# Performance work log

Hardware: AMD Instinct MI355X
Metric: run time of the kernel (lower is better)

The kernel has to match this reference:

```python
"""Two-layer interleaved hybrid decoder trunk with adaLN conditioning and macaron SwiGLU.

Layer i uses token mixer (i mod 2) alone:
  mixer 0 = DSA-style sparse attention (lightning indexer, per-query top-k key selection,
            attention over the GATHERED keys, NoPE, per-head QK RMS-norm, GQA),
  mixer 1 = RWKV-7 time mixing (token shift, data-dependent decay, generalised delta-rule
            vector-valued state update, per-head GroupNorm, bonus term, low-rank gate).
Every layer:  h += 1/2 * gate1 * FFN_a(mod1(rms(h)))
              h += gate2 * Mixer(mod2(rms(h)))
              h += 1/2 * gate3 * FFN_b(mod3(rms(h)))
with shift/scale/gate from an adaLN projection of the per-sequence conditioning vector c.

Inputs:  x (BATCH, SEQ, D_MODEL), c (BATCH, D_MODEL), plus parameters.
Output:  (BATCH, SEQ, D_MODEL).
"""
import jax, jax.numpy as jnp
from jax import lax
import numpy as np

D_MODEL = 1024
BATCH = 8
SEQ = 4096
DEPTH = 2

N_MIXERS = 2
N_A_LAYERS = (DEPTH + 1) // 2
N_B_LAYERS = DEPTH // 2

N_HEADS = 16
HEAD_DIM = 64
N_KV_HEADS = 4
GROUP = N_HEADS // N_KV_HEADS
IDX_HEADS = 8
IDX_DIM = 64
TOPK_MAX = 256
Q_BLOCK = 128
Q_W = N_HEADS * HEAD_DIM
KV_W = N_KV_HEADS * HEAD_DIM
IQ_W = IDX_HEADS * IDX_DIM
DSA_WIDTHS = (Q_W, KV_W, KV_W, IQ_W, IDX_DIM, IDX_HEADS)
DSA_IN = sum(DSA_WIDTHS)
DSA_SPLITS = tuple(int(s) for s in np.cumsum(DSA_WIDTHS)[:-1])

RWKV_HEAD = 64
RWKV_HEADS = D_MODEL // RWKV_HEAD
DECAY_LORA = 64
AAA_LORA = 64
GATE_LORA = 160
GN_EPS = 64e-5

D_FF = 2816
N_MOD = 9
RMS_EPS = 1e-6


def rms(x):
    xf = x.astype(jnp.float32)
    return (xf * lax.rsqrt(jnp.mean(xf * xf, axis=-1, keepdims=True) + RMS_EPS)).astype(x.dtype)


def modulate(h, shift, scale):
    return rms(h) * (1 + scale[:, None, :]) + shift[:, None, :]


def swiglu(x, w_gu, w_down):
    gate, up = jnp.split(x @ w_gu, 2, axis=-1)
    return (jax.nn.silu(gate) * up) @ w_down


def dsa_mixer(x, w_in, q_norm, k_norm, ik_norm, w_out):
    B, S, _ = x.shape
    k_top = min(TOPK_MAX, S // 4)
    q, k, v, iq, ik, iw = jnp.split(x @ w_in, DSA_SPLITS, axis=-1)
    q = rms(q.reshape(B, S, N_KV_HEADS, GROUP, HEAD_DIM)) * q_norm
    k = rms(k.reshape(B, S, N_KV_HEADS, HEAD_DIM)) * k_norm
    v = v.reshape(B, S, N_KV_HEADS, HEAD_DIM)
    iq = iq.reshape(B, S, IDX_HEADS, IDX_DIM)
    ik = rms(ik) * ik_norm
    iw = iw * (IDX_HEADS ** -0.5 * IDX_DIM ** -0.5)
    nb = S // Q_BLOCK
    key_pos = jnp.arange(S)

    def to_blocks(a):
        return jnp.moveaxis(a.reshape(B, nb, Q_BLOCK, *a.shape[2:]), 1, 0)

    def block(args):
        qb, iqb, iwb, start = args
        qpos = start + jnp.arange(Q_BLOCK)
        rel = jax.nn.relu(jnp.einsum('bqhd,bsd->bqhs', iqb, ik))
        score = jnp.einsum('bqhs,bqh->bqs', rel, iwb).astype(jnp.float32)
        causal = key_pos[None, :] <= qpos[:, None]
        score = jnp.where(causal[None], score, -jnp.inf)
        _, sel = lax.top_k(score, k_top)
        valid = sel <= qpos[None, :, None]
        k_sel = jax.vmap(lambda kk, ii: kk[ii])(k, sel)
        v_sel = jax.vmap(lambda vv, ii: vv[ii])(v, sel)
        logits = jnp.einsum('bqhgd,bqkhd->bqhgk', qb, k_sel).astype(jnp.float32) * (HEAD_DIM ** -0.5)
        logits = jnp.where(valid[:, :, None, None, :], logits, -jnp.inf)
        p = jax.nn.softmax(logits, axis=-1).astype(v.dtype)
        return jnp.einsum('bqhgk,bqkhd->bqhgd', p, v_sel)

    starts = jnp.arange(nb, dtype=jnp.int32) * Q_BLOCK
    o = lax.map(block, (to_blocks(q), to_blocks(iq), to_blocks(iw), starts))
    o = jnp.moveaxis(o, 0, 1).reshape(B, S, Q_W)
    return o @ w_out


def rwkv7_mixer(x, mu, w_rkv, w0, w1, w2, a0, a1, a2, g1, g2, k_k, k_a, r_k, ln_w, ln_b, w_out):
    B, S, D = x.shape
    H, N = RWKV_HEADS, RWKV_HEAD
    f32 = jnp.float32
    xx = jnp.pad(x, ((0, 0), (1, 0), (0, 0)))[:, :-1] - x
    xrkv = x[None] + xx[None] * mu[:3, None, None, :]
    r, k, v = jnp.einsum('nbsd,nde->nbse', xrkv, w_rkv)
    xw = x + xx * mu[3]
    xa = x + xx * mu[4]
    xg = x + xx * mu[5]
    w_log = -jax.nn.softplus(-(w0 + jnp.tanh(xw @ w1) @ w2)) - 0.5
    decay = jnp.exp(-jnp.exp(w_log.astype(f32)))
    a = jax.nn.sigmoid(a0 + (xa @ a1) @ a2)
    g = jax.nn.sigmoid(xg @ g1) @ g2
    kk = (k * k_k).astype(f32).reshape(B, S, H, N)
    kk = kk / jnp.maximum(jnp.sqrt(jnp.sum(kk * kk, axis=-1, keepdims=True)), 1e-12)
    k = k * (1 + (a - 1) * k_a)
    rh = r.astype(f32).reshape(B, S, H, N)
    kh = k.astype(f32).reshape(B, S, H, N)
    vh = v.astype(f32).reshape(B, S, H, N)
    ah = a.astype(f32).reshape(B, S, H, N)
    wh = decay.reshape(B, S, H, N)
    bh = kk * ah

    def step(state, inp):
        r_t, w_t, k_t, v_t, kk_t, b_t = inp
        sa = jnp.einsum('bhvk,bhk->bhv', state, -kk_t)
        state = (state * w_t[:, :, None, :] + sa[..., None] * b_t[:, :, None, :]
                 + v_t[..., None] * k_t[:, :, None, :])
        return state, jnp.einsum('bhvk,bhk->bhv', state, r_t)

    tf = lambda t: jnp.moveaxis(t, 1, 0)
    state0 = jnp.zeros((B, H, N, N), f32)
    _, y = lax.scan(step, state0, (tf(rh), tf(wh), tf(kh), tf(vh), tf(kk), tf(bh)))
    y = jnp.moveaxis(y, 0, 1)
    mean = jnp.mean(y, axis=-1, keepdims=True)
    var = jnp.mean(jnp.square(y - mean), axis=-1, keepdims=True)
    yn = ((y - mean) * lax.rsqrt(var + GN_EPS)).reshape(B, S, D) * ln_w.astype(f32) + ln_b.astype(f32)
    bonus = (jnp.sum(rh * kh * r_k.astype(f32), axis=-1, keepdims=True) * vh).reshape(B, S, D)
    out = ((yn + bonus).astype(x.dtype)) * g
    return out @ w_out


def setup_inputs(seed: int = 0) -> dict:
    key = jax.random.key(seed)
    ks = jax.random.split(key, 32)
    f32 = jnp.float32
    D = D_MODEL

    def nrm(k, shape, fan_in, scale=1.0):
        return jax.random.normal(k, shape, f32) * (scale * fan_in ** -0.5)

    def near_one(k, shape):
        return 1.0 + 0.02 * jax.random.normal(k, shape, f32)

    return {
        "x": jax.random.normal(ks[0], (BATCH, SEQ, D), f32),
        "c": jax.random.normal(ks[1], (BATCH, D), f32),
        "ada_w": nrm(ks[2], (DEPTH, D, N_MOD * D), D, 0.5),
        "ada_b": 0.02 * jax.random.normal(ks[3], (DEPTH, N_MOD * D), f32),
        "ffn_w_gu": nrm(ks[4], (DEPTH, 2, D, 2 * D_FF), D),
        "ffn_w_down": nrm(ks[5], (DEPTH, 2, D_FF, D), D_FF),
        "dsa_w_in": nrm(ks[6], (N_A_LAYERS, D, DSA_IN), D),
        "dsa_q_norm": near_one(ks[7], (N_A_LAYERS, HEAD_DIM)),
        "dsa_k_norm": near_one(ks[8], (N_A_LAYERS, HEAD_DIM)),
        "dsa_ik_norm": near_one(ks[9], (N_A_LAYERS, IDX_DIM)),
        "dsa_w_out": nrm(ks[10], (N_A_LAYERS, Q_W, D), Q_W),
        "rwkv_mu": jax.random.uniform(ks[11], (N_B_LAYERS, 6, D), f32),
        "rwkv_w_rkv": nrm(ks[12], (N_B_LAYERS, 3, D, D), D),
        "rwkv_w0": jax.random.uniform(ks[13], (N_B_LAYERS, D), f32, -6.0, -1.0),
        "rwkv_w1": nrm(ks[14], (N_B_LAYERS, D, DECAY_LORA), D),
        "rwkv_w2": nrm(ks[15], (N_B_LAYERS, DECAY_LORA, D), DECAY_LORA, 0.1),
        "rwkv_a0": 0.1 * jax.random.normal(ks[16], (N_B_LAYERS, D), f32),
        "rwkv_a1": nrm(ks[17], (N_B_LAYERS, D, AAA_LORA), D),
        "rwkv_a2": nrm(ks[18], (N_B_LAYERS, AAA_LORA, D), AAA_LORA, 0.5),
        "rwkv_g1": nrm(ks[19], (N_B_LAYERS, D, GATE_LORA), D),
        "rwkv_g2": nrm(ks[20], (N_B_LAYERS, GATE_LORA, D), GATE_LORA),
        "rwkv_k_k": 0.85 + 0.02 * jax.random.normal(ks[21], (N_B_LAYERS, D), f32),
        "rwkv_k_a": near_one(ks[22], (N_B_LAYERS, D)),
        "rwkv_r_k": 0.1 * jax.random.normal(ks[23], (N_B_LAYERS, RWKV_HEADS, RWKV_HEAD), f32),
        "rwkv_ln_w": near_one(ks[24], (N_B_LAYERS, D)),
        "rwkv_ln_b": 0.02 * jax.random.normal(ks[25], (N_B_LAYERS, D), f32),
        "rwkv_w_out": nrm(ks[26], (N_B_LAYERS, D, D), D),
    }


def reference(x, c, ada_w, ada_b, ffn_w_gu, ffn_w_down, dsa_w_in, dsa_q_norm, dsa_k_norm,
              dsa_ik_norm, dsa_w_out, rwkv_mu, rwkv_w_rkv, rwkv_w0, rwkv_w1, rwkv_w2, rwkv_a0,
              rwkv_a1, rwkv_a2, rwkv_g1, rwkv_g2, rwkv_k_k, rwkv_k_a, rwkv_r_k, rwkv_ln_w,
              rwkv_ln_b, rwkv_w_out):
    h = x
    c_act = jax.nn.silu(c)
    for i in range(DEPTH):
        mod = c_act @ ada_w[i] + ada_b[i]
        sh1, sc1, gt1, sh2, sc2, gt2, sh3, sc3, gt3 = jnp.split(mod, N_MOD, axis=-1)
        h = h + 0.5 * gt1[:, None, :] * swiglu(modulate(h, sh1, sc1), ffn_w_gu[i, 0], ffn_w_down[i, 0])
        u = modulate(h, sh2, sc2)
        j = i // N_MIXERS
        if i % N_MIXERS == 0:
            m = dsa_mixer(u, dsa_w_in[j], dsa_q_norm[j], dsa_k_norm[j], dsa_ik_norm[j], dsa_w_out[j])
        else:
            m = rwkv7_mixer(u, rwkv_mu[j], rwkv_w_rkv[j], rwkv_w0[j], rwkv_w1[j], rwkv_w2[j],
                            rwkv_a0[j], rwkv_a1[j], rwkv_a2[j], rwkv_g1[j], rwkv_g2[j],
                            rwkv_k_k[j], rwkv_k_a[j], rwkv_r_k[j], rwkv_ln_w[j], rwkv_ln_b[j],
                            rwkv_w_out[j])
        h = h + gt2[:, None, :] * m
        h = h + 0.5 * gt3[:, None, :] * swiglu(modulate(h, sh3, sc3), ffn_w_gu[i, 1], ffn_w_down[i, 1])
    return h
```

## Files before the change

kernel.hip:

```cpp
#include <hip/hip_runtime.h>
#include <hip/hip_cooperative_groups.h>
#include <cstdio>
#include <cstdint>
namespace cg = cooperative_groups;
namespace pg8 {
#define PG8_LAS __attribute__((address_space(3)))
typedef unsigned short bf16_t;
typedef short bf16x8 __attribute__((ext_vector_type(8)));
typedef float f32x4 __attribute__((ext_vector_type(4)));
typedef unsigned u32x4 __attribute__((ext_vector_type(4)));
constexpr int BM = 256, BK = 64, HALF = 128, HTB = HALF * BK * 2  , STAGE_BYTES = 8 * HTB, NXCD = 8, WGM = 8;

__host__ __device__ __forceinline__ int lds_byte(int r, int c) { const int st = (r >> 4) * 2 + (c >> 5), rr = r & 15, cc = c & 31, ob = rr * 64 + cc * 2; return st * 1024 + (ob ^ (((ob >> 9) & 1) << 5)); }
__host__ __device__ __forceinline__ void stage_rc(int b, int& R, int& C) { const int st = b / 1024, sb = b % 1024, swz = sb ^ (((sb >> 9) & 1) << 5); R = (st >> 1) * 16 + swz / 64; C = (st & 1) * 32 + (swz % 64) / 2; }
__host__ __device__ __forceinline__ int perm32(int rho) { const int n = rho >> 4, i = rho & 15; return 8 * (i >> 2) + 4 * n + (i & 3); }

struct Unit { int pm, pn; };
struct Gemm { const bf16_t* A; const bf16_t* Bt; int M, N, K, lda; };

struct StaticOrder {
    int nM, nN, nwg, G, c;
    __host__ __device__ void init(int M, int N, int G_, int c_) { nM = M / BM; nN = N / BM; nwg = nM * nN; G = G_; c = c_; }
    __host__ __device__ bool next(int i, Unit& u) const {
        const long L = (long)i * G + c; if (L >= nwg) return false;
// ... 496 lines not shown
                    }
                    u32x4 w; w.x = cvt_pk_bf16(v0[0], v0[1]); w.y = cvt_pk_bf16(v0[2], v0[3]); w.z = cvt_pk_bf16(v1[0], v1[1]); w.w = cvt_pk_bf16(v1[2], v1[3]);
                    *(u32x4*)rowp = w; }
        }
    }
};
}

template <bool ALIGN = true, class Epi> __device__ __forceinline__ void run_gemm(unsigned char* lds, const bf16* A, int lda, const bf16* Bt, int Mrows, int N, int K, const Epi& E) {
    asm volatile("" : "+s"(A), "+s"(Bt), "+s"(K));
    pg8::Gemm g{A, Bt, Mrows, N, K, lda}; pg8::StaticOrder S; S.init(Mrows, N, (int)gridDim.x, (int)blockIdx.x);
    pg8::gemm_phase<Epi, pg8::StaticOrder, ALIGN, true>((PG8_LAS unsigned char*)lds, g, S, E);
}
#define XB_TMO      128
#define XB_XCNT(j)  (256  + 64 * (j))
#define XB_XSUB(j)  (1280 + 64 * (j))
#define XB_XGEN(j)  (2304 + 64 * (j))
#define XB_TOP      3328
#define XB_TOPGEN   3392
#define XCD_BAR_WORDS 3456
#define XB_SPIN_CAP (1u << 18)

__device__ __forceinline__ unsigned xb_ld(unsigned* p)              { return __hip_atomic_load(p, __ATOMIC_RELAXED, __HIP_MEMORY_SCOPE_AGENT); }
__device__ __forceinline__ unsigned xb_add(unsigned* p, unsigned v) { return __hip_atomic_fetch_add(p, v, __ATOMIC_RELAXED, __HIP_MEMORY_SCOPE_AGENT); }
__device__ __forceinline__ unsigned xb_xcc_id() { return (unsigned)__builtin_amdgcn_s_getreg((3 << 11) | 20) & 0xFu; }
#define XB_SPIN(cond, bar) do { unsigned _sp = 0; while (cond) { __builtin_amdgcn_s_sleep(1); \
    if ((++_sp & 255u) == 0u) { if (xb_ld(&(bar)[XB_TMO])) break; if (_sp > XB_SPIN_CAP) { atomicAdd(&(bar)[XB_TMO], 1u); break; } } } } while (0)

struct XcdBarrier {
    unsigned* bar; unsigned x;
    volatile LAS unsigned* st;
};

__device__ __forceinline__ XcdBarrier xcd_barrier_post(unsigned* bar, volatile LAS unsigned* st) {
    XcdBarrier b; b.bar = bar; b.x = xb_xcc_id(); b.st = st;
    if (threadIdx.x == 0) (void)xb_add(&bar[XB_XCNT(b.x)], 1u);
    return b;
}
__device__ __forceinline__ void xcd_barrier_complete(unsigned* bar, unsigned x, unsigned& nloc, unsigned& nx) {
    const unsigned G = gridDim.x * gridDim.y * gridDim.z;
    unsigned sum, cnt, mine, sp = 0u;
    for (;;) {
        sum = 0u; cnt = 0u; mine = 0u;
#pragma unroll
        for (unsigned j = 0; j < 16; ++j) { const unsigned c = xb_ld(&bar[XB_XCNT(j)]); sum += c; cnt += (c > 0u) ? 1u : 0u; mine = (j == x) ? c : mine; }
        if (sum == G) break;
        __builtin_amdgcn_s_sleep(1);
        if ((++sp & 255u) == 0u) { if (xb_ld(&bar[XB_TMO])) break; if (sp > XB_SPIN_CAP) { atomicAdd(&bar[XB_TMO], 1u); break; } }
    }
    nloc = mine > 0u ? mine : 1u; nx = cnt > 0u ? cnt : 1u;
}

__device__ __forceinline__ void xcd_barrier(const XcdBarrier& b) {
    asm volatile("s_waitcnt vmcnt(0)" ::: "memory");
    __syncthreads();
    if (threadIdx.x == 0) {
        unsigned* bar = b.bar;
        __builtin_amdgcn_s_waitcnt(0);
        unsigned nloc = b.st[0], nx = b.st[1];
        if (nloc == 0u) { xcd_barrier_complete(bar, b.x, nloc, nx); b.st[0] = nloc; b.st[1] = nx; }
        const unsigned old = xb_add(&bar[XB_XSUB(b.x)], 1u);
        const unsigned gen = old / nloc;
        if (old + 1u == (gen + 1u) * nloc) {
            __builtin_amdgcn_fence(__ATOMIC_RELEASE, "agent");
            asm volatile("s_waitcnt vmcnt(0)" ::: "memory");
            const unsigned og = xb_add(&bar[XB_TOP], 1u);
            const unsigned tg = og / nx;
            if (og + 1u == (tg + 1u) * nx) xb_add(&bar[XB_TOPGEN], 1u);
            else XB_SPIN(xb_ld(&bar[XB_TOPGEN]) == tg, bar);
            __builtin_amdgcn_fence(__ATOMIC_ACQUIRE, "agent");
            xb_add(&bar[XB_XGEN(b.x)], 1u);
            asm volatile("s_waitcnt vmcnt(0)" ::: "memory");
        } else {
            XB_SPIN(xb_ld(&bar[XB_XGEN(b.x)]) == gen, bar);
            __builtin_amdgcn_fence(__ATOMIC_ACQUIRE, "agent");
            asm volatile("s_waitcnt vmcnt(0)" ::: "memory");
        }
    }
    __syncthreads();
}

constexpr int QKVI_LD = DSA_N;
constexpr float QSCALE = 0.18033688011112042f;
constexpr float IWSCALE = 0.04419417382415922f;

__device__ __forceinline__ void dsa_prep(const Args& a, unsigned char* lds, int tid) {
    asm volatile("" : "+v"(tid));
    unsigned char* ws = a.ws;
    const bf16* QKVI = (const bf16*)(ws + WS_QKVI);
    bf16* QN = (bf16*)(ws + WS_QN); bf16* KN = (bf16*)(ws + WS_KN); bf16* VT = (bf16*)(ws + WS_VT); bf16* IKN = (bf16*)(ws + WS_IKN); float* IW = (float*)(ws + WS_IW);
    bf16* vt = (bf16*)lds;
    const int lane = tid & 63, w = tid >> 6, sub = lane & 15, grp = lane >> 4;
    const f32x4 qn = *(const f32x4*)(a.in[I_QNORM] + 4 * sub), kn = *(const f32x4*)(a.in[I_KNORM] + 4 * sub), ikn = *(const f32x4*)(a.in[I_IKNORM] + 4 * sub);
    for (int blk = blockIdx.x; blk < M / 64; blk += gridDim.x) {
        const int t0 = blk * 64, b = t0 >> 12, tt0 = t0 & (SEQ - 1);
#pragma unroll 4
        for (int i = 0; i < 8; ++i) {
            const int row = t0 + 8 * w + i;
            const bf16* src = QKVI + (size_t)row * QKVI_LD;
#pragma unroll
            for (int j = 0; j < 5; ++j) {
                const int hh = j * 4 + grp, col = hh * 64 + 4 * sub;
                const u32x2 x = *(const u32x2*)(src + col);
                f32x4 v = (f32x4){bflo(x.x), bfhi(x.x), bflo(x.y), bfhi(x.y)};
                float ss = (v.x * v.x + v.y * v.y) + (v.z * v.z + v.w * v.w);
                ss = row16_sum(ss);
                const float rstd = __builtin_amdgcn_rsqf(ss * (1.f / 64.f) + 1e-6f);
                if (j < 4) { v = v * rstd * qn * QSCALE; u32x2 o; o.x = pk2(v.x, v.y); o.y = pk2(v.z, v.w); *(u32x2*)(QN + (size_t)row * D + col) = o; }
                else { v = v * rstd * kn; u32x2 o; o.x = pk2(v.x, v.y); o.y = pk2(v.z, v.w); *(u32x2*)(KN + (size_t)row * 256 + (col - 1024)) = o; }
            }
            {
                const u32x2 x = *(const u32x2*)(src + 2048 + 4 * sub);
                f32x4 v = (f32x4){bflo(x.x), bfhi(x.x), bflo(x.y), bfhi(x.y)};
                float ss = (v.x * v.x + v.y * v.y) + (v.z * v.z + v.w * v.w);
                ss = row16_sum(ss);
                const float rstd = __builtin_amdgcn_rsqf(ss * (1.f / 64.f) + 1e-6f);
                v = v * rstd * ikn;
                if (grp == 0) { u32x2 o; o.x = pk2(v.x, v.y); o.y = pk2(v.z, v.w); *(u32x2*)(IKN + (size_t)row * 64 + 4 * sub) = o; }
                if (lane < 8) IW[(size_t)row * 8 + lane] = bf2f(src[2112 + lane]) * IWSCALE;
            }
        }
        for (int task = tid; task < 64 * 64; task += NTHREADS) {
            const int tok = task >> 6, c4 = task & 63;
            const u32x2 x = *(const u32x2*)(QKVI + (size_t)(t0 + tok) * QKVI_LD + 1280 + 4 * c4);
            vt[(4 * c4 + 0) * 72 + tok] = (bf16)(x.x & 0xffffu); vt[(4 * c4 + 1) * 72 + tok] = (bf16)(x.x >> 16);
            vt[(4 * c4 + 2) * 72 + tok] = (bf16)(x.y & 0xffffu); vt[(4 * c4 + 3) * 72 + tok] = (bf16)(x.y >> 16);
        }
        __syncthreads();
        {
            const int col = tid >> 1, half = tid & 1;
            bf16* dst = VT + ((size_t)(b * 4 + (col >> 6)) * 64 + (col & 63)) * SEQ + tt0 + half * 32;
#pragma unroll
            for (int i = 0; i < 4; ++i) *(u32x4*)(dst + 8 * i) = *(const u32x4*)(vt + col * 72 + half * 32 + 8 * i);
        }
        __syncthreads();
    }
}

__device__ __forceinline__ u64 cmp_ge_mask(unsigned v, unsigned c) { u64 m; asm("v_cmp_ge_u32_e64 %0, %1, %2" : "=s"(m) : "v"(v), "s"(c)); return m; }
__device__ __forceinline__ unsigned f2key(float f) { const unsigned u = __builtin_bit_cast(unsigned, f); return (u & 0x80000000u) ? ~u : (u | 0x80000000u); }

template <bool DO_SELECT> __device__ __forceinline__ void dsa_index(const Args& a, unsigned char* lds, int tid) {
    asm volatile("" : "+v"(tid));
    unsigned char* ws = a.ws;
    const bf16* QKVI = (const bf16*)(ws + WS_QKVI); const bf16* IKN = (const bf16*)(ws + WS_IKN); const float* IW = (const float*)(ws + WS_IW);
    u64* MASK = (u64*)(ws + WS_MASK);
    float* scl = (float*)lds;
    const int lane = tid & 63, w = __builtin_amdgcn_readfirstlane(tid >> 6), hi = lane >> 5, l32 = lane & 31;
    const int G = gridDim.x;
    for (int r = blockIdx.x; r < M / 8; r += G) {
        const int b = r >> 9; int qi = r & 511; if ((r >> 9) & 1) qi = 511 - qi;
        const int q0 = qi * 8, nch = (q0 >> 6) + 1;
        const size_t rowb = (size_t)b * SEQ;
        bf16x8 af[2][4];
#pragma unroll
        for (int rb = 0; rb < 2; ++rb)
#pragma unroll
            for (int ks = 0; ks < 4; ++ks)
                af[rb][ks] = *(const bf16x8*)(QKVI + (rowb + q0 + rb * 4 + (l32 >> 3)) * QKVI_LD + 1536 + (l32 & 7) * 64 + 16 * ks + 8 * hi);
        f32x4 iwv[8];
#pragma unroll
        for (int q = 0; q < 8; ++q) iwv[q] = *(const f32x4*)(IW + (rowb + q0 + q) * 8 + 4 * hi);
        for (int ch = w; ch < nch; ch += 8) {
            float part[2][8];
#pragma unroll
            for (int cb = 0; cb < 2; ++cb) {
                bf16x8 bfr[4];
#pragma unroll
                for (int ks = 0; ks < 4; ++ks) bfr[ks] = *(const bf16x8*)(IKN + (rowb + ch * 64 + cb * 32 + l32) * 64 + 16 * ks + 8 * hi);
#pragma unroll
                for (int rb = 0; rb < 2; ++rb) {
                    f32x16 acc;
#pragma unroll
                    for (int e = 0; e < 16; ++e) acc[e] = 0.f;
#pragma unroll
                    for (int ks = 0; ks < 4; ++ks) acc = __builtin_amdgcn_mfma_f32_32x32x16_bf16(af[rb][ks], bfr[ks], acc, 0, 0, 0);
#pragma unroll
                    for (int q4 = 0; q4 < 4; ++q4) {
                        float s = 0.f;
#pragma unroll
                        for (int e = 0; e < 4; ++e) s = fmaf(fmaxf(acc[4 * q4 + e], 0.f), iwv[rb * 4 + q4][e], s);
                        part[cb][rb * 4 + q4] = s;
                    }
                }
            }
#pragma unroll
            for (int q = 0; q < 8; ++q) {
                const float send = hi ? part[0][q] : part[1][q];
                const float recv = __shfl_xor(send, 32);
                float sc = (hi ? part[1][q] : part[0][q]) + recv;
                const int key = ch * 64 + lane;
                if (key > q0 + q) sc = -INFINITY;
                scl[q * SEQ + key] = sc;
            }
        }
        __syncthreads();
        if (DO_SELECT) {
            const int q = q0 + w, nreg = (q >> 6) + 1;
            unsigned u[64];
#pragma unroll
            for (int i = 0; i < 64; ++i) {
                unsigned v = 0u;
                if (i < nreg) { const int key = i * 64 + lane; const float f = scl[w * SEQ + key]; v = (key <= q) ? f2key(f) : 0u; }
                u[i] = v;
            }
            u64 myword = 0ull;
            if (q + 1 <= 256) {
#pragma unroll
                for (int i = 0; i < 64; ++i) { const u64 wd = __ballot(i * 64 + lane <= q); if (lane == i) myword = wd; }
            } else {
                unsigned prefix = 0u, ecand = 0u; bool exact = false;
                for (int bit = 31; bit >= 0; --bit) {
                    const unsigned cand = prefix | (1u << bit);
                    int cnt = 0;
#pragma unroll
                    for (int g = 0; g < 8; ++g) {
                        if (g * 8 < nreg) {
                            u64 m0, m1, m2, m3, m4, m5, m6, m7;
                            asm("v_cmp_ge_u32_e64 %0, %8, %16\n\tv_cmp_ge_u32_e64 %1, %9, %16\n\tv_cmp_ge_u32_e64 %2, %10, %16\n\tv_cmp_ge_u32_e64 %3, %11, %16\n\t"
                                "v_cmp_ge_u32_e64 %4, %12, %16\n\tv_cmp_ge_u32_e64 %5, %13, %16\n\tv_cmp_ge_u32_e64 %6, %14, %16\n\tv_cmp_ge_u32_e64 %7, %15, %16"
                                : "=&s"(m0), "=&s"(m1), "=&s"(m2), "=&s"(m3), "=&s"(m4), "=&s"(m5), "=&s"(m6), "=&s"(m7)
                                : "v"(u[g * 8 + 0]), "v"(u[g * 8 + 1]), "v"(u[g * 8 + 2]), "v"(u[g * 8 + 3]), "v"(u[g * 8 + 4]), "v"(u[g * 8 + 5]), "v"(u[g * 8 + 6]), "v"(u[g * 8 + 7]), "s"(cand));
                            cnt += (__builtin_popcountll(m0) + __builtin_popcountll(m1)) + (__builtin_popcountll(m2) + __builtin_popcountll(m3))
                                 + (__builtin_popcountll(m4) + __builtin_popcountll(m5)) + (__builtin_popcountll(m6) + __builtin_popcountll(m7));
                        }
                    }
                    if (cnt == 256) { exact = true; ecand = cand; break; }
                    if (cnt > 256) prefix = cand;
                }
                if (exact) {
#pragma unroll
                    for (int i = 0; i < 64; ++i) { const u64 wd = __ballot(u[i] >= ecand); if (lane == i) myword = wd; }
                } else {
                    const unsigned T = prefix;
                    int ngt = 0;
#pragma unroll
                    for (int i = 0; i < 64; ++i) ngt += __builtin_popcountll(__ballot(u[i] > T));
                    int need = 256 - ngt;
#pragma unroll
                    for (int i = 0; i < 64; ++i) {
                        const u64 gt = __ballot(u[i] > T); u64 eq = __ballot(u[i] == T);
                        while (__builtin_popcountll(eq) > need) eq &= ~(1ull << (63 - __builtin_clzll(eq)));
                        need -= __builtin_popcountll(eq);
                        const u64 wd = gt | eq; if (lane == i) myword = wd;
                    }
                }
            }
            MASK[(rowb + q) * 64 + lane] = myword;
        }
        __syncthreads();
    }
}

template <int PV> __device__ __forceinline__ void dsa_attn(const Args& a, unsigned char* lds, int tid) {
    asm volatile("" : "+v"(tid));
    unsigned char* ws = a.ws;
    const bf16* QN = (const bf16*)(ws + WS_QN); const bf16* KN = (const bf16*)(ws + WS_KN); const bf16* VT = (const bf16*)(ws + WS_VT);
    const u64* MASK = (const u64*)(ws + WS_MASK);
    bf16* O = (bf16*)(ws + (PV == 0 ? WS_QN : WS_U));
    bf16* ksm = (bf16*)lds;
    bf16* vsm = (bf16*)(lds + 4 * 64 * 72 * 2);
    const int lane = tid & 63, w = __builtin_amdgcn_readfirstlane(tid >> 6), hi = lane >> 5, l32 = lane & 31;
    const int srow = tid >> 3, sc16 = tid & 7;
    float nB;
    { float mq = fabsf(a.in[I_QNORM][lane]), mk = fabsf(a.in[I_KNORM][lane]);
#pragma unroll
      for (int o = 1; o < 64; o <<= 1) { mq = fmaxf(mq, __shfl_xor(mq, o)); mk = fmaxf(mk, __shfl_xor(mk, o)); }
      nB = -(64.0f * QSCALE * 1.02f) * mq * mk; }
    for (int c = blockIdx.x; c < 256; c += gridDim.x)
    for (int k = 0; k < 8; ++k) {
        const int bg = (c >> 6) + 4 * k, b = bg >> 2, g = bg & 3;
        int qt = c & 63; if (k & 1) qt = 63 - qt;
        const int hq = g * 4 + (w & 3), qb = qt * 64 + (w >> 2) * 32 + l32;
        const size_t rowb = (size_t)b * SEQ;
        const int ntile = qt + 1;
        bf16x8 qf[4];
#pragma unroll
        for (int ks = 0; ks < 4; ++ks) qf[ks] = *(const bf16x8*)(QN + (rowb + qb) * D + hq * 64 + 16 * ks + 8 * hi);
        const bf16* kg = KN + (rowb + srow) * 256 + g * 64 + sc16 * 8;
        const bf16* vg = VT + ((size_t)(b * 4 + g) * 64 + srow) * SEQ + sc16 * 8;
        const u64* mrow = MASK + (rowb + qb) * 64;
        u32x4 kr0 = *(const u32x4*)kg, vr0 = *(const u32x4*)vg, kr1 = kr0, vr1 = vr0;
        if (ntile > 1) { kr1 = *(const u32x4*)(kg + (size_t)64 * 256); vr1 = *(const u32x4*)(vg + 64); }
        *(u32x4*)(ksm + srow * 72 + sc16 * 8) = kr0; *(u32x4*)(vsm + srow * 72 + sc16 * 8) = vr0;
        *(u32x4*)(ksm + 64 * 72 + srow * 72 + sc16 * 8) = kr1; *(u32x4*)(vsm + 64 * 72 + srow * 72 + sc16 * 8) = vr1;
        __syncthreads();
        f32x16 o0, o1;
#pragma unroll
        for (int e = 0; e < 16; ++e) { o0[e] = 0.f; o1[e] = 0.f; }
        float lsum = 0.f;
        u64 mwa = mrow[0], mwb = (ntile > 1) ? mrow[1] : 0ull;
#define ATT_QK(KB_, P0, P1) do { const bf16* kb_ = (KB_); \
            _Pragma("unroll") for (int e = 0; e < 16; ++e) { P0[e] = nB; P1[e] = nB; } \
            __builtin_amdgcn_s_setprio(1); \
            if (PV != 4) _Pragma("unroll") for (int ks = 0; ks < 4; ++ks) { \
                const bf16x8 ka = *(const bf16x8*)(kb_ + l32 * 72 + 16 * ks + 8 * hi); \
                const bf16x8 kc = *(const bf16x8*)(kb_ + (32 + l32) * 72 + 16 * ks + 8 * hi); \
                P0 = __builtin_amdgcn_mfma_f32_32x32x16_bf16(ka, qf[ks], P0, 0, 0, 0); \
                P1 = __builtin_amdgcn_mfma_f32_32x32x16_bf16(kc, qf[ks], P1, 0, 0, 0); } \
            __builtin_amdgcn_s_setprio(0); } while (0)
#define ATT_SM(MW_, P0, P1) do { const u64 mw = (MW_); \
            const unsigned m0 = (unsigned)mw >> (4 * hi), m1 = (unsigned)(mw >> 32) >> (4 * hi); \
            float ps = 0.f, ps2 = 0.f; \
            if (PV != 2) _Pragma("unroll") for (int v = 0; v < 16; ++v) { \
                const int cbit = 8 * (v >> 2) + (v & 3); \
                int t0, t1; asm("v_bfe_i32 %0, %1, %2, 1" : "=v"(t0) : "v"(m0), "n"(cbit)); asm("v_bfe_i32 %0, %1, %2, 1" : "=v"(t1) : "v"(m1), "n"(cbit)); \
                P0[v] = __builtin_bit_cast(float, __builtin_bit_cast(int, __builtin_amdgcn_exp2f(P0[v])) & t0); \
                P1[v] = __builtin_bit_cast(float, __builtin_bit_cast(int, __builtin_amdgcn_exp2f(P1[v])) & t1); \
                asm("v_add_f32 %0, %1, %0" : "+v"(ps) : "v"(P0[v])); asm("v_add_f32 %0, %1, %0" : "+v"(ps2) : "v"(P1[v])); } \
            lsum += ps + ps2; } while (0)
#define ATT_PV(VB_, P0, P1) do { const bf16* vb_ = (VB_); __builtin_amdgcn_s_setprio(1); \
            if (PV == 3) { lsum += P0[0] + P1[5]; } else \
            _Pragma("unroll") for (int kb = 0; kb < 2; ++kb) \
            _Pragma("unroll") for (int s = 0; s < 2; ++s) { \
                    u32x4 pb; \
                    if (kb == 0) { pb.x = pk2(P0[8 * s + 0], P0[8 * s + 1]); pb.y = pk2(P0[8 * s + 2], P0[8 * s + 3]); pb.z = pk2(P0[8 * s + 4], P0[8 * s + 5]); pb.w = pk2(P0[8 * s + 6], P0[8 * s + 7]); } \
                    else         { pb.x = pk2(P1[8 * s + 0], P1[8 * s + 1]); pb.y = pk2(P1[8 * s + 2], P1[8 * s + 3]); pb.z = pk2(P1[8 * s + 4], P1[8 * s + 5]); pb.w = pk2(P1[8 * s + 6], P1[8 * s + 7]); } \
                    const bf16x8 pbv = __builtin_bit_cast(bf16x8, pb); \
                    const int base = kb * 32 + 16 * s + 4 * hi; \
                    { const u32x2 lo = *(const u32x2*)(vb_ + l32 * 72 + base), hi2 = *(const u32x2*)(vb_ + l32 * 72 + base + 8); \
                      const u32x4 va = (u32x4){lo.x, lo.y, hi2.x, hi2.y}; \
                      o0 = __builtin_amdgcn_mfma_f32_32x32x16_bf16(__builtin_bit_cast(bf16x8, va), pbv, o0, 0, 0, 0); } \
                    { const u32x2 lo = *(const u32x2*)(vb_ + (32 + l32) * 72 + base), hi2 = *(const u32x2*)(vb_ + (32 + l32) * 72 + base + 8); \
                      const u32x4 va = (u32x4){lo.x, lo.y, hi2.x, hi2.y}; \
                      o1 = __builtin_amdgcn_mfma_f32_32x32x16_bf16(__builtin_bit_cast(bf16x8, va), pbv, o1, 0, 0, 0); } } \
        __builtin_amdgcn_s_setprio(0); } while (0)
        for (int j = 0; j < ntile; j += 2) {
            const int set = (j >> 1) & 1;
            const bool have2 = (j + 1 < ntile), more0 = (j + 2 < ntile), more1 = (j + 3 < ntile);
            if (more0) { kr0 = *(const u32x4*)(kg + (size_t)(j + 2) * 64 * 256); vr0 = *(const u32x4*)(vg + (j + 2) * 64); }
            if (more1) { kr1 = *(const u32x4*)(kg + (size_t)(j + 3) * 64 * 256); vr1 = *(const u32x4*)(vg + (j + 3) * 64); }
            const u64 mw0 = mwa, mw1 = mwb;
            if (more0) mwa = mrow[j + 2];
            if (more1) mwb = mrow[j + 3];
            const bf16* kA = ksm + (2 * set) * 64 * 72; const bf16* vA = vsm + (2 * set) * 64 * 72;
            const bf16* kB = kA + 64 * 72; const bf16* vB = vA + 64 * 72;
            f32x16 pa0, pa1;
            if (have2) {
                f32x16 pb0, pb1;
                if (w < 4) {
                    ATT_QK(kA, pa0, pa1); ATT_QK(kB, pb0, pb1); ATT_SM(mw0, pa0, pa1); ATT_PV(vA, pa0, pa1); ATT_SM(mw1, pb0, pb1); ATT_PV(vB, pb0, pb1);
                } else {
                    ATT_QK(kA, pa0, pa1); ATT_SM(mw0, pa0, pa1); ATT_QK(kB, pb0, pb1); ATT_PV(vA, pa0, pa1); ATT_SM(mw1, pb0, pb1); ATT_PV(vB, pb0, pb1);
                }
            } else { ATT_QK(kA, pa0, pa1); ATT_SM(mw0, pa0, pa1); ATT_PV(vA, pa0, pa1); }
            if (more0) { *(u32x4*)(ksm + (2 * (set ^ 1)) * 64 * 72 + srow * 72 + sc16 * 8) = kr0; *(u32x4*)(vsm + (2 * (set ^ 1)) * 64 * 72 + srow * 72 + sc16 * 8) = vr0; }
            if (more1) { *(u32x4*)(ksm + (2 * (set ^ 1) + 1) * 64 * 72 + srow * 72 + sc16 * 8) = kr1; *(u32x4*)(vsm + (2 * (set ^ 1) + 1) * 64 * 72 + srow * 72 + sc16 * 8) = vr1; }
            __syncthreads();
        }
#undef ATT_QK
#undef ATT_SM
#undef ATT_PV
        const float ltot = lsum + __shfl_xor(lsum, 32);
        const float inv = 1.0f / ltot;
        bf16* orow = O + (rowb + qb) * D + hq * 64 + 4 * hi;
#pragma unroll
        for (int v4 = 0; v4 < 4; ++v4) {
            u32x2 x; x.x = pk2(o0[4 * v4] * inv, o0[4 * v4 + 1] * inv); x.y = pk2(o0[4 * v4 + 2] * inv, o0[4 * v4 + 3] * inv);
            *(u32x2*)(orow + 8 * v4) = x;
            u32x2 y; y.x = pk2(o1[4 * v4] * inv, o1[4 * v4 + 1] * inv); y.y = pk2(o1[4 * v4 + 2] * inv, o1[4 * v4 + 3] * inv);
            *(u32x2*)(orow + 32 + 8 * v4) = y;
        }
    }
}

__device__ __forceinline__ void dsa_mixer(const Args& a, unsigned char* lds, const XcdBarrier& bar, const float* modl, int tid) {
    unsigned char* ws = a.ws;
    bf16* U = (bf16*)(ws + WS_U);
    float* PART = (float*)(ws + WS_PART); const float* BV = (const float*)(ws + WS_BIAS);
    { pg8::EpiBf16<3> E{(bf16*)(ws + WS_QKVI), DSA_N, PART, BV + BV_DSA}; run_gemm(lds, U, D, (const bf16*)(ws + WS_WDSAIN), M, DSA_N, D, E); }
    xcd_barrier(bar);
    for (int rep = 0; rep < REP_DPREP; ++rep) { dsa_prep(a, lds, tid); xcd_barrier(bar); }
#if defined(PROBE_NOSEL)
    dsa_index<false>(a, lds, tid); xcd_barrier(bar);
#endif
    for (int rep = 0; rep < REP_INDEX; ++rep) { dsa_index<true>(a, lds, tid); xcd_barrier(bar); }
#if defined(PROBE_ATTN)
    dsa_attn<PROBE_ATTN>(a, lds, tid); xcd_barrier(bar);
#endif
    dsa_attn<0>(a, lds, tid); xcd_barrier(bar);
    { pg8::EpiResid<true, false> E{a.out, a.out, modl + 5 * D, U, modl + 7 * D, PART}; run_gemm(lds, (const bf16*)(ws + WS_QN), D, (const bf16*)(ws + WS_WDSAOUT), M, D, D, E); }
    xcd_barrier(bar);
}
__device__ __forceinline__ float afma(float a, float b, float c) { float d; asm("v_fma_f32 %0, %1, %2, %3" : "=v"(d) : "v"(a), "v"(b), "v"(c)); return d; }
__device__ __forceinline__ float amul(float a, float b) { float d; asm("v_mul_f32 %0, %1, %2" : "=v"(d) : "v"(a), "v"(b)); return d; }
constexpr int EA_LD = 2048;
template <int PMODE> __device__ __forceinline__ void rwkv_scan(const Args& a, unsigned char* lds, int tid) {
    asm volatile("" : "+v"(tid));
    unsigned char* ws = a.ws;
    const bf16* RK = (const bf16*)(ws + WS_RK); const bf16* EA = (const bf16*)(ws + WS_A2); bf16* Y = (bf16*)(ws + WS_Y);
    float* vecs = (float*)lds;
    float* ybuf = (float*)(lds + 2 * 6 * 32 * 64 * 4);
    const int lane = tid & 63, w = __builtin_amdgcn_readfirstlane(tid >> 6), slice = lane & 15, rin = w * 4 + (lane >> 4);
    const int ts = tid >> 4, cgp = tid & 15;
    for (int unit = blockIdx.x; unit < 256; unit += gridDim.x) {
        const int chain = unit >> 1, half = unit & 1, b = chain >> 4, h = chain & 15;
        const size_t rowb = (size_t)b * SEQ;
        const f32x4 kkp = *(const f32x4*)(a.in[I_KK] + h * 64 + 4 * cgp), kap = *(const f32x4*)(a.in[I_KA] + h * 64 + 4 * cgp);
        u32x2 rr, rk, rv, re, ra;
#define SCAN_LOAD(c) do { const size_t row_ = rowb + (c) * 32 + ts; const bf16* p_ = RK + row_ * RW_N + h * 64 + 4 * cgp; \
            rr = *(const u32x2*)p_; rk = *(const u32x2*)(p_ + 1024); rv = *(const u32x2*)(p_ + 2048); \
            const bf16* q_ = EA + row_ * EA_LD + h * 64 + 4 * cgp; re = *(const u32x2*)q_; ra = *(const u32x2*)(q_ + 1024); } while (0)
#define SCAN_STORE(buf) do { float* base_ = vecs + (buf) * 6 * 2048 + ts * 64 + 4 * cgp; \
            const f32x4 r4 = (f32x4){bflo(rr.x), bfhi(rr.x), bflo(rr.y), bfhi(rr.y)}, k4 = (f32x4){bflo(rk.x), bfhi(rk.x), bflo(rk.y), bfhi(rk.y)}; \
            const f32x4 v4 = (f32x4){bflo(rv.x), bfhi(rv.x), bflo(rv.y), bfhi(rv.y)}, e4 = (f32x4){bflo(re.x), bfhi(re.x), bflo(re.y), bfhi(re.y)}; \
            const f32x4 a4 = (f32x4){bflo(ra.x), bfhi(ra.x), bflo(ra.y), bfhi(ra.y)}; \
            f32x4 w4; w4.x = __expf(-e4.x); w4.y = __expf(-e4.y); w4.z = __expf(-e4.z); w4.w = __expf(-e4.w); \
            const f32x4 kraw = k4 * kkp; float ss_ = (kraw.x * kraw.x + kraw.y * kraw.y) + (kraw.z * kraw.z + kraw.w * kraw.w); ss_ = row16_sum(ss_); \
            const float inv_ = __builtin_amdgcn_rsqf(fmaxf(ss_, 1e-24f)); const f32x4 kkn = kraw * inv_; \
            const f32x4 kt = k4 * ((a4 - 1.0f) * kap + 1.0f); const f32x4 bv = kkn * a4; \
            *(f32x4*)(base_) = r4; *(f32x4*)(base_ + 2048) = w4; *(f32x4*)(base_ + 2 * 2048) = kt; *(f32x4*)(base_ + 3 * 2048) = -kkn; \
            *(f32x4*)(base_ + 4 * 2048) = bv; *(f32x4*)(base_ + 5 * 2048) = v4; } while (0)
        SCAN_LOAD(0); SCAN_STORE(0);
        __syncthreads();
        float s0 = 0.f, s1 = 0.f, s2 = 0.f, s3 = 0.f;
        for (int c = 0; c < SEQ / 32; ++c) {
            const int buf = c & 1;
            if (c + 1 < SEQ / 32) SCAN_LOAD(c + 1);
            if (PMODE != 1) {
                const float* vb = vecs + buf * 6 * 2048 + 4 * slice;
                const float* vv = vecs + buf * 6 * 2048 + 5 * 2048 + half * 32 + rin;
                float* yb = ybuf + buf * 4096 + rin * 4 + (slice >> 2);
                f32x4 r4 = *(const f32x4*)(vb), w4 = *(const f32x4*)(vb + 2048), k4 = *(const f32x4*)(vb + 2 * 2048);
                f32x4 n4 = *(const f32x4*)(vb + 3 * 2048), b4 = *(const f32x4*)(vb + 4 * 2048);
                float v1 = *vv;
#pragma unroll 8
                for (int t = 0; t < 32; ++t) {
                    const int tn = (t + 1) & 31;
                    const f32x4 r4n = *(const f32x4*)(vb + tn * 64), w4n = *(const f32x4*)(vb + 2048 + tn * 64), k4n = *(const f32x4*)(vb + 2 * 2048 + tn * 64);
                    const f32x4 n4n = *(const f32x4*)(vb + 3 * 2048 + tn * 64), b4n = *(const f32x4*)(vb + 4 * 2048 + tn * 64);
                    const float v1n = vv[tn * 64];
                    float sa = afma(s1, n4.y, amul(s0, n4.x)) + afma(s3, n4.w, amul(s2, n4.z));
                    sa = row16_sum(sa);
                    s0 = afma(s0, w4.x, amul(b4.x, sa)); s1 = afma(s1, w4.y, amul(b4.y, sa)); s2 = afma(s2, w4.z, amul(b4.z, sa)); s3 = afma(s3, w4.w, amul(b4.w, sa));
                    s0 = afma(k4.x, v1, s0); s1 = afma(k4.y, v1, s1); s2 = afma(k4.z, v1, s2); s3 = afma(k4.w, v1, s3);
                    float y = afma(s1, r4.y, amul(s0, r4.x)) + afma(s3, r4.w, amul(s2, r4.z));
                    y += dppf<0xB1>(y); y += dppf<0x4E>(y);
                    yb[t * 128] = y;
                    r4 = r4n; w4 = w4n; k4 = k4n; n4 = n4n; b4 = b4n; v1 = v1n;
                }
            }
            if (c + 1 < SEQ / 32) SCAN_STORE(buf ^ 1);
            __syncthreads();
            {
                const f32x4 ya = *(const f32x4*)(ybuf + buf * 4096 + ts * 128 + 8 * cgp), yb4 = *(const f32x4*)(ybuf + buf * 4096 + ts * 128 + 8 * cgp + 4);
                *(unsigned*)(Y + (rowb + c * 32 + ts) * D + h * 64 + half * 32 + 2 * cgp) = pk2((ya.x + ya.y) + (ya.z + ya.w), (yb4.x + yb4.y) + (yb4.z + yb4.w));
            }
        }
        __syncthreads();
#undef SCAN_LOAD
#undef SCAN_STORE
    }
}

__device__ __forceinline__ void rwkv_post(const Args& a, int tid) {
    asm volatile("" : "+v"(tid));
    unsigned char* ws = a.ws;
    const bf16* RK = (const bf16*)(ws + WS_RK); const bf16* EA = (const bf16*)(ws + WS_A2); bf16* Y = (bf16*)(ws + WS_Y);
    const int lane = tid & 63, sub = lane & 15, grp = lane >> 4;
    const int gw = blockIdx.x * 8 + (tid >> 6), NGW = gridDim.x * 8;
    for (int row = gw; row < M; row += NGW) {
#pragma unroll
        for (int pass = 0; pass < 4; ++pass) {
            const int c = (pass * 4 + grp) * 64 + 4 * sub;
            const u32x2 yy = *(const u32x2*)(Y + (size_t)row * D + c);
            const bf16* p = RK + (size_t)row * RW_N + c;
            const u32x2 rr = *(const u32x2*)p, rk = *(const u32x2*)(p + 1024), rv = *(const u32x2*)(p + 2048);
            const u32x2 gg = *(const u32x2*)(EA + (size_t)row * EA_LD + c), aa = *(const u32x2*)(EA + (size_t)row * EA_LD + 1024 + c);
            const f32x4 y4 = (f32x4){bflo(yy.x), bfhi(yy.x), bflo(yy.y), bfhi(yy.y)};
            const f32x4 r4 = (f32x4){bflo(rr.x), bfhi(rr.x), bflo(rr.y), bfhi(rr.y)}, k4 = (f32x4){bflo(rk.x), bfhi(rk.x), bflo(rk.y), bfhi(rk.y)};
            const f32x4 v4 = (f32x4){bflo(rv.x), bfhi(rv.x), bflo(rv.y), bfhi(rv.y)}, g4 = (f32x4){bflo(gg.x), bfhi(gg.x), bflo(gg.y), bfhi(gg.y)};
            const f32x4 a4 = (f32x4){bflo(aa.x), bfhi(aa.x), bflo(aa.y), bfhi(aa.y)};
            const f32x4 kap = *(const f32x4*)(a.in[I_KA] + c), rkp = *(const f32x4*)(a.in[I_RK] + c), lw = *(const f32x4*)(a.in[I_LNW] + c), lb = *(const f32x4*)(a.in[I_LNB] + c);
            const float mean = row16_sum((y4.x + y4.y) + (y4.z + y4.w)) * (1.f / 64.f);
            const f32x4 d4 = y4 - mean;
            const float var = row16_sum((d4.x * d4.x + d4.y * d4.y) + (d4.z * d4.z + d4.w * d4.w)) * (1.f / 64.f);
            const float rstd = __builtin_amdgcn_rsqf(var + 64e-5f);
            const f32x4 kt = k4 * ((a4 - 1.0f) * kap + 1.0f);
            const f32x4 rkk = r4 * kt * rkp;
// ... 121 lines not shown
```

Baseline: 5.196 ms.

## Remap indexer A-fragment rows to drop cross-half shuffle; remove setprio in attention

The lightning indexer's A-fragment row mapping is permuted so each lane's MFMA accumulator holds all 8 index-head products for two whole queries. The weighted ReLU reduction can then finish in-lane, with no __shfl_xor across wave halves and no intermediate part array. Index weights are loaded per query pair to match the new mapping. Separately, s_setprio raise/lower around the QK and PV MFMA blocks in sparse attention is removed, which may change how waves interleave.

```diff
diff --git a/kernel.hip b/kernel.hip
--- a/kernel.hip
+++ b/kernel.hip
@@ -672,22 +672,25 @@
         const int b = r >> 9; int qi = r & 511; if ((r >> 9) & 1) qi = 511 - qi;
         const int q0 = qi * 8, nch = (q0 >> 6) + 1;
         const size_t rowb = (size_t)b * SEQ;
+        const int a_ql = 2 * ((l32 >> 2) & 1) + (l32 >> 4), a_h = ((l32 >> 3) & 1) * 4 + (l32 & 3);
         bf16x8 af[2][4];
 #pragma unroll
         for (int rb = 0; rb < 2; ++rb)
 #pragma unroll
             for (int ks = 0; ks < 4; ++ks)
-                af[rb][ks] = *(const bf16x8*)(QKVI + (rowb + q0 + rb * 4 + (l32 >> 3)) * QKVI_LD + 1536 + (l32 & 7) * 64 + 16 * ks + 8 * hi);
-        f32x4 iwv[8];
-#pragma unroll
-        for (int q = 0; q < 8; ++q) iwv[q] = *(const f32x4*)(IW + (rowb + q0 + q) * 8 + 4 * hi);
+                af[rb][ks] = *(const bf16x8*)(QKVI + (rowb + q0 + rb * 4 + a_ql) * QKVI_LD + 1536 + a_h * 64 + 16 * ks + 8 * hi);
+        f32x4 iwv[2][2][2];
+#pragma unroll
+        for (int rb = 0; rb < 2; ++rb)
+#pragma unroll
+            for (int jj = 0; jj < 2; ++jj) { const float* ip = IW + (rowb + q0 + rb * 4 + 2 * hi + jj) * 8; iwv[rb][jj][0] = *(const f32x4*)ip; iwv[rb][jj][1] = *(const f32x4*)(ip + 4); }
         for (int ch = w; ch < nch; ch += 8) {
-            float part[2][8];
 #pragma unroll
             for (int cb = 0; cb < 2; ++cb) {
                 bf16x8 bfr[4];
 #pragma unroll
                 for (int ks = 0; ks < 4; ++ks) bfr[ks] = *(const bf16x8*)(IKN + (rowb + ch * 64 + cb * 32 + l32) * 64 + 16 * ks + 8 * hi);
+                const int key = ch * 64 + cb * 32 + l32;
 #pragma unroll
                 for (int rb = 0; rb < 2; ++rb) {
                     f32x16 acc;
@@ -696,22 +699,15 @@
 #pragma unroll
                     for (int ks = 0; ks < 4; ++ks) acc = __builtin_amdgcn_mfma_f32_32x32x16_bf16(af[rb][ks], bfr[ks], acc, 0, 0, 0);
 #pragma unroll
-                    for (int q4 = 0; q4 < 4; ++q4) {
-                        float s = 0.f;
-#pragma unroll
-                        for (int e = 0; e < 4; ++e) s = fmaf(fmaxf(acc[4 * q4 + e], 0.f), iwv[rb * 4 + q4][e], s);
-                        part[cb][rb * 4 + q4] = s;
+                    for (int jj = 0; jj < 2; ++jj) {
+                        float sc = 0.f;
+#pragma unroll
+                        for (int e = 0; e < 8; ++e) sc = fmaf(fmaxf(acc[8 * jj + e], 0.f), iwv[rb][jj][e >> 2][e & 3], sc);
+                        const int q = rb * 4 + 2 * hi + jj;
+                        if (key > q0 + q) sc = -INFINITY;
+                        scl[q * SEQ + key] = sc;
                     }
                 }
-            }
-#pragma unroll
-            for (int q = 0; q < 8; ++q) {
-                const float send = hi ? part[0][q] : part[1][q];
-                const float recv = __shfl_xor(send, 32);
-                float sc = (hi ? part[1][q] : part[0][q]) + recv;
-                const int key = ch * 64 + lane;
-                if (key > q0 + q) sc = -INFINITY;
-                scl[q * SEQ + key] = sc;
             }
         }
         __syncthreads();
@@ -812,13 +808,11 @@
         u64 mwa = mrow[0], mwb = (ntile > 1) ? mrow[1] : 0ull;
 #define ATT_QK(KB_, P0, P1) do { const bf16* kb_ = (KB_); \
             _Pragma("unroll") for (int e = 0; e < 16; ++e) { P0[e] = nB; P1[e] = nB; } \
-            __builtin_amdgcn_s_setprio(1); \
             if (PV != 4) _Pragma("unroll") for (int ks = 0; ks < 4; ++ks) { \
                 const bf16x8 ka = *(const bf16x8*)(kb_ + l32 * 72 + 16 * ks + 8 * hi); \
                 const bf16x8 kc = *(const bf16x8*)(kb_ + (32 + l32) * 72 + 16 * ks + 8 * hi); \
                 P0 = __builtin_amdgcn_mfma_f32_32x32x16_bf16(ka, qf[ks], P0, 0, 0, 0); \
-                P1 = __builtin_amdgcn_mfma_f32_32x32x16_bf16(kc, qf[ks], P1, 0, 0, 0); } \
-            __builtin_amdgcn_s_setprio(0); } while (0)
+                P1 = __builtin_amdgcn_mfma_f32_32x32x16_bf16(kc, qf[ks], P1, 0, 0, 0); } } while (0)
 #define ATT_SM(MW_, P0, P1) do { const u64 mw = (MW_); \
             const unsigned m0 = (unsigned)mw >> (4 * hi), m1 = (unsigned)(mw >> 32) >> (4 * hi); \
             float ps = 0.f, ps2 = 0.f; \
@@ -829,7 +823,7 @@
                 P1[v] = __builtin_bit_cast(float, __builtin_bit_cast(int, __builtin_amdgcn_exp2f(P1[v])) & t1); \
                 asm("v_add_f32 %0, %1, %0" : "+v"(ps) : "v"(P0[v])); asm("v_add_f32 %0, %1, %0" : "+v"(ps2) : "v"(P1[v])); } \
             lsum += ps + ps2; } while (0)
-#define ATT_PV(VB_, P0, P1) do { const bf16* vb_ = (VB_); __builtin_amdgcn_s_setprio(1); \
+#define ATT_PV(VB_, P0, P1) do { const bf16* vb_ = (VB_); \
             if (PV == 3) { lsum += P0[0] + P1[5]; } else \
             _Pragma("unroll") for (int kb = 0; kb < 2; ++kb) \
             _Pragma("unroll") for (int s = 0; s < 2; ++s) { \
@@ -844,7 +838,7 @@
                     { const u32x2 lo = *(const u32x2*)(vb_ + (32 + l32) * 72 + base), hi2 = *(const u32x2*)(vb_ + (32 + l32) * 72 + base + 8); \
                       const u32x4 va = (u32x4){lo.x, lo.y, hi2.x, hi2.y}; \
                       o1 = __builtin_amdgcn_mfma_f32_32x32x16_bf16(__builtin_bit_cast(bf16x8, va), pbv, o1, 0, 0, 0); } } \
-        __builtin_amdgcn_s_setprio(0); } while (0)
+        } while (0)
         for (int j = 0; j < ntile; j += 2) {
             const int set = (j >> 1) & 1;
             const bool have2 = (j + 1 < ntile), more0 = (j + 2 < ntile), more1 = (j + 3 < ntile);
```

Result: no change. 5.163 ms, median of 2 (-0.6%).
